# Kernel optimization log

Measured on AMD Instinct MI355X. Metric: run time of the kernel, lower is better.

## Reference

```python
import math
import jax
import jax.numpy as jnp
from jax import lax

D_MODEL = 1024
BATCH = 16
SEQ = 4096
DEPTH = 4

GRID_W = 64
CTX_LEN = 256
EPS = 1e-6
ROPE_THETA = 10000.0
Q_BLOCK = 128

BRANCH_WIDTH = D_MODEL // 2
N_BRANCH = 3
DA_HEADS = 4
DA_V_DIM = BRANCH_WIDTH // DA_HEADS
DA_QK_DIM = DA_V_DIM // 2
POOL_WINDOWS = (2, 4, 8, 16)
POOL_GROUPS = 4
POOL_GROUP = BRANCH_WIDTH // POOL_GROUPS
WA_HEAD_DIM = 64
WA_HEADS = BRANCH_WIDTH // WA_HEAD_DIM
WA_KV_HEADS = 2
WA_GROUP = WA_HEADS // WA_KV_HEADS
WA_WINDOW = 128
WA_BLOCK = 128
D_FF = ((8 * D_MODEL + 3 * 256 - 1) // (3 * 256)) * 256
IN_SPLITS = (
    DA_HEADS * 2 * DA_QK_DIM,
    DA_HEADS * 2 * DA_QK_DIM,
    DA_HEADS * DA_V_DIM,
    BRANCH_WIDTH,
    WA_HEADS * WA_HEAD_DIM,
    WA_KV_HEADS * WA_HEAD_DIM,
    WA_KV_HEADS * WA_HEAD_DIM,
    N_BRANCH * D_MODEL,
)
IN_WIDTH = (3 * DA_HEADS * 2 * DA_QK_DIM - DA_HEADS * 2 * DA_QK_DIM + DA_HEADS * DA_V_DIM
            + BRANCH_WIDTH + WA_HEADS * WA_HEAD_DIM + 2 * WA_KV_HEADS * WA_HEAD_DIM
            + N_BRANCH * D_MODEL)


def rms_norm(x, g):
    xf = x.astype(jnp.float32)
    y = xf * lax.rsqrt(jnp.mean(xf * xf, axis=-1, keepdims=True) + EPS)
    return (y * g.astype(jnp.float32)).astype(x.dtype)


def modulate(x, g, shift, scale):
    return rms_norm(x, g) * (1 + scale) + shift


def axial_rope_tables(n, dim):
    rows = n // GRID_W
    row = jnp.repeat(jnp.arange(rows, dtype=jnp.float32), GRID_W)
    col = jnp.tile(jnp.arange(GRID_W, dtype=jnp.float32), rows)
    n_freq = dim // 4
    inv = ROPE_THETA ** (-jnp.arange(n_freq, dtype=jnp.float32) / n_freq)
    ang = jnp.concatenate([row[:, None] * inv, col[:, None] * inv], axis=-1)
    return jnp.cos(ang), jnp.sin(ang)


def apply_rope(x, cos, sin):
    shp = (cos.shape[0],) + (1,) * (x.ndim - 3) + (cos.shape[1],)
    cs = cos.reshape(shp).astype(x.dtype)
    sn = sin.reshape(shp).astype(x.dtype)
    x1 = x[..., 0::2]
    x2 = x[..., 1::2]
    return jnp.stack([x1 * cs - x2 * sn, x1 * sn + x2 * cs], axis=-1).reshape(x.shape)


def split_mixer_inputs(z):
    b, n = z.shape[:2]
    parts = []
    start = 0
    for w in IN_SPLITS:
        parts.append(z[..., start:start + w])
        start += w
    qa, ka, va, u, qw, kw, vw, gates = parts
    return (qa.reshape(b, n, DA_HEADS, 2, DA_QK_DIM),
            ka.reshape(b, n, DA_HEADS, 2, DA_QK_DIM),
            va.reshape(b, n, DA_HEADS, DA_V_DIM),
            u,
            qw.reshape(b, n, WA_HEADS, WA_HEAD_DIM),
            kw.reshape(b, n, WA_KV_HEADS, WA_HEAD_DIM),
            vw.reshape(b, n, WA_KV_HEADS, WA_HEAD_DIM),
            gates)


def diff_attention(q, k, v, lam, g_sub, lam_init):
    b, nq = q.shape[:2]
    nb = nq // Q_BLOCK
    qb = q.reshape((b, nb, Q_BLOCK) + q.shape[2:]).swapaxes(0, 1)
    scale = DA_QK_DIM ** -0.5

    def one(qblk):
        s = jnp.einsum('bqhsd,bkhsd->bhsqk', qblk, k).astype(jnp.float32) * scale
        p = jax.nn.softmax(s, axis=-1)
        a = p[:, :, 0] - lam * p[:, :, 1]
        return jnp.einsum('bhqk,bkhe->bqhe', a.astype(v.dtype), v)

    o = lax.map(one, qb).swapaxes(0, 1).reshape(b, nq, DA_HEADS, DA_V_DIM)
    o = rms_norm(o, g_sub) * (1 - lam_init)
    return o.reshape(b, nq, DA_HEADS * DA_V_DIM)


def multiscale_pool(u, w_pool, pool_scale):
    b, n, _ = u.shape
    uf = u.reshape(b, n, POOL_GROUPS, POOL_GROUP).astype(jnp.float32)
    csum = jnp.concatenate([jnp.zeros((b, 1, POOL_GROUPS, POOL_GROUP), jnp.float32),
                            lax.cumsum(uf, axis=1)], axis=1)
    w = jnp.array(POOL_WINDOWS, dtype=jnp.int32)
    t = jnp.arange(n, dtype=jnp.int32)[:, None]
    lo = jnp.clip(t - w // 2, 0, n)
    hi = jnp.clip(t + w - w // 2, 0, n)
    grp = jnp.arange(POOL_GROUPS)[None, :]
    wsum = csum[:, hi, grp] - csum[:, lo, grp]
    count = (hi - lo).astype(jnp.float32)[..., None]
    pooled = (wsum / count - uf).astype(u.dtype)
    y = jnp.einsum('bngc,gcd->bngd', pooled, w_pool).reshape(b, n, BRANCH_WIDTH)
    return y * pool_scale


def sink_softmax(s, sink):
    sk = sink.astype(jnp.float32)[:, :, None, None]
    m = jnp.maximum(jnp.max(s, axis=-1, keepdims=True), sk)
    e = jnp.exp(s - m)
    return e / (jnp.sum(e, axis=-1, keepdims=True) + jnp.exp(sk - m))


def window_sink_attention(q, k, v, kc, vc, sink):
    b, n = q.shape[:2]
    nb = n // WA_BLOCK
    pad = ((0, 0), (WA_BLOCK, WA_BLOCK), (0, 0), (0, 0))
    kp = jnp.pad(k, pad)
    vp = jnp.pad(v, pad)
    qb = q.reshape(b, nb, WA_BLOCK, WA_KV_HEADS, WA_GROUP, WA_HEAD_DIM).swapaxes(0, 1)
    sink_g = sink.reshape(WA_KV_HEADS, WA_GROUP)
    scale = WA_HEAD_DIM ** -0.5
    band = 3 * WA_BLOCK
    rel = jnp.arange(band)[None, :] - WA_BLOCK - jnp.arange(WA_BLOCK)[:, None]
    band_ok = jnp.abs(rel) <= WA_WINDOW

    def one(args):
        i, qblk = args
        kb = lax.dynamic_slice_in_dim(kp, i * WA_BLOCK, band, axis=1)
        vb = lax.dynamic_slice_in_dim(vp, i * WA_BLOCK, band, axis=1)
        kpos = (i - 1) * WA_BLOCK + jnp.arange(band)
        ok = band_ok & ((kpos >= 0) & (kpos < n))[None, :]
        s_band = jnp.einsum('bqkgd,bjkd->bkgqj', qblk, kb).astype(jnp.float32) * scale
        s_band = jnp.where(ok, s_band, -jnp.inf)
        s_ctx = jnp.einsum('bqkgd,bjkd->bkgqj', qblk, kc).astype(jnp.float32) * scale
        p = sink_softmax(jnp.concatenate([s_band, s_ctx], axis=-1), sink_g)
        vv = jnp.concatenate([vb, vc], axis=1)
        return jnp.einsum('bkgqj,bjkd->bqkgd', p.astype(v.dtype), vv)

    o = lax.map(one, (jnp.arange(nb, dtype=jnp.int32), qb))
    return o.swapaxes(0, 1).reshape(b, n, WA_HEADS * WA_HEAD_DIM)


def context_sink_attention(q, k, v, sink):
    b, n = q.shape[:2]
    qg = q.reshape(b, n, WA_KV_HEADS, WA_GROUP, WA_HEAD_DIM)
    s = jnp.einsum('bqkgd,bjkd->bkgqj', qg, k).astype(jnp.float32) * WA_HEAD_DIM ** -0.5
    p = sink_softmax(s, sink.reshape(WA_KV_HEADS, WA_GROUP))
    o = jnp.einsum('bkgqj,bjkd->bqkgd', p.astype(v.dtype), v)
    return o.reshape(b, n, WA_HEADS * WA_HEAD_DIM)


def merge_branches(ya, yb, yc, gates, w_branch, w_out):
    b, n = gates.shape[:2]
    g = jax.nn.sigmoid(gates.reshape(b, n, N_BRANCH, D_MODEL))
    m = (g[:, :, 0] * (ya @ w_branch[0]) + g[:, :, 1] * (yb @ w_branch[1])
         + g[:, :, 2] * (yc @ w_branch[2]))
    return m @ w_out


def swiglu(h, w_in, w_out):
    gate, up = jnp.split(h @ w_in, 2, axis=-1)
    return (jax.nn.silu(gate) * up) @ w_out


def setup_inputs(seed: int = 0) -> dict:
    key = jax.random.key(seed)
    ks = jax.random.split(key, 17)

    def nrm(k, shape, s):
        return jax.random.normal(k, shape, jnp.float32) * s

    return {
        'x': nrm(ks[0], (BATCH, SEQ, D_MODEL), 1.0),
        'c': nrm(ks[1], (BATCH, D_MODEL), 1.0),
        'ctx': nrm(ks[2], (BATCH, CTX_LEN, D_MODEL), 1.0),
        'c_ctx': nrm(ks[3], (D_MODEL,), 1.0),
        'w_ada': nrm(ks[4], (DEPTH, D_MODEL, 6 * D_MODEL), 0.5 * D_MODEL ** -0.5),
        'b_ada': nrm(ks[5], (DEPTH, 6 * D_MODEL), 0.02),
        'norm_g': 1.0 + nrm(ks[6], (DEPTH, 4, D_MODEL), 0.02),
        'w_in': nrm(ks[7], (DEPTH, D_MODEL, IN_WIDTH), D_MODEL ** -0.5),
        'da_lambda': nrm(ks[8], (DEPTH, 4, DA_QK_DIM), 0.1),
        'da_subln_g': 1.0 + nrm(ks[9], (DEPTH, DA_V_DIM), 0.02),
        'pool_w': nrm(ks[10], (DEPTH, POOL_GROUPS, POOL_GROUP, POOL_GROUP), POOL_GROUP ** -0.5),
        'pool_scale': 1.0 + nrm(ks[11], (DEPTH, BRANCH_WIDTH), 0.02),
        'wa_sink': nrm(ks[12], (DEPTH, WA_HEADS), 0.5),
        'w_branch': nrm(ks[13], (DEPTH, N_BRANCH, BRANCH_WIDTH, D_MODEL), BRANCH_WIDTH ** -0.5),
        'w_out': nrm(ks[14], (DEPTH, D_MODEL, D_MODEL), D_MODEL ** -0.5),
        'w_ffn_in': nrm(ks[15], (DEPTH, D_MODEL, 2 * D_FF), D_MODEL ** -0.5),
        'w_ffn_out': nrm(ks[16], (DEPTH, D_FF, D_MODEL), D_FF ** -0.5),
    }


def reference(x, c, ctx, c_ctx, w_ada, b_ada, norm_g, w_in, da_lambda, da_subln_g,
              pool_w, pool_scale, wa_sink, w_branch, w_out, w_ffn_in, w_ffn_out):
    n = x.shape[1]
    cos_a, sin_a = axial_rope_tables(n, DA_QK_DIM)
    cos_w, sin_w = axial_rope_tables(n, WA_HEAD_DIM)
    xc = ctx
    for l in range(DEPTH):
        mod_x = jnp.split((jax.nn.silu(c) @ w_ada[l] + b_ada[l])[:, None, :], 6, axis=-1)
        mod_c = jnp.split((jax.nn.silu(c_ctx) @ w_ada[l] + b_ada[l])[None, None, :], 6, axis=-1)
        lam_init = 0.8 - 0.6 * math.exp(-0.3 * l)
        lp = da_lambda[l].astype(jnp.float32)
        lam = jnp.exp(jnp.sum(lp[0] * lp[1])) - jnp.exp(jnp.sum(lp[2] * lp[3])) + lam_init

        hc = modulate(xc, norm_g[l, 0], mod_c[0], mod_c[1])
        qac, kac, vac, uc, qwc, kwc, vwc, gatec = split_mixer_inputs(hc @ w_in[l])

        h = modulate(x, norm_g[l, 0], mod_x[0], mod_x[1])
        qa, ka, va, u, qw, kw, vw, gate = split_mixer_inputs(h @ w_in[l])
        qa = apply_rope(qa, cos_a, sin_a)
        ka = apply_rope(ka, cos_a, sin_a)
        qw = apply_rope(qw, cos_w, sin_w)
        kw = apply_rope(kw, cos_w, sin_w)
        ya = diff_attention(qa, jnp.concatenate([ka, kac], axis=1),
                            jnp.concatenate([va, vac], axis=1), lam, da_subln_g[l], lam_init)
        yb = multiscale_pool(u, pool_w[l], pool_scale[l])
        yc = window_sink_attention(qw, kw, vw, kwc, vwc, wa_sink[l])
        mix = merge_branches(ya, yb, yc, gate, w_branch[l], w_out[l])
        x = x + mod_x[2] * rms_norm(mix, norm_g[l, 1])
        h2 = modulate(x, norm_g[l, 2], mod_x[3], mod_x[4])
        x = x + mod_x[5] * rms_norm(swiglu(h2, w_ffn_in[l], w_ffn_out[l]), norm_g[l, 3])

        if l < DEPTH - 1:
            yac = diff_attention(qac, kac, vac, lam, da_subln_g[l], lam_init)
            ybc = multiscale_pool(uc, pool_w[l], pool_scale[l])
            ycc = context_sink_attention(qwc, kwc, vwc, wa_sink[l])
            mixc = merge_branches(yac, ybc, ycc, gatec, w_branch[l], w_out[l])
            xc = xc + mod_c[2] * rms_norm(mixc, norm_g[l, 1])
            h2c = modulate(xc, norm_g[l, 2], mod_c[3], mod_c[4])
            xc = xc + mod_c[5] * rms_norm(swiglu(h2c, w_ffn_in[l], w_ffn_out[l]), norm_g[l, 3])
    return x
```

## Files before the change

### kernel.hip

```cpp
#include <hip/hip_runtime.h>
#include <hip/hip_cooperative_groups.h>
#include <cstdio>
#include <cstdint>
namespace cg = cooperative_groups;

#define LAS __attribute__((address_space(3)))
typedef unsigned short bf16_t;
typedef short bf16x8 __attribute__((ext_vector_type(8)));
typedef short s16x4 __attribute__((ext_vector_type(4)));
typedef float f32x4 __attribute__((ext_vector_type(4)));
typedef float f32x16 __attribute__((ext_vector_type(16)));
typedef unsigned u32x4 __attribute__((ext_vector_type(4)));
typedef unsigned u32x2 __attribute__((ext_vector_type(2)));
#define DI __device__ __forceinline__
#define GAS __attribute__((address_space(1)))

constexpr int NBATCH = 16, SEQ = 4096, CTXL = 256, NB = SEQ + CTXL  , ROWS = NBATCH * NB  ;
constexpr int DM = 1024, DEPTH = 4, INW = 5888, DFF = 2816, ZLD = INW, MODW = 6 * DM, NMOD = 17;
constexpr float EPS = 1e-6f;
constexpr int ZC_QA = 0, ZC_KA = 512, ZC_VA = 1024, ZC_U = 1536, ZC_QW = 2048, ZC_KW = 2560, ZC_VW = 2688, ZC_G = 2816, ZC_M = 1024, ZC_PL = 512;
constexpr size_t MiB = 1u << 20;
constexpr size_t WS_LAM = 0, WS_TAB = 4096, WS_BAR = 128 * 1024, WS_MOD = 1 * MiB, WS_ROPE = 3 * MiB, WS_SS = 4 * MiB, WS_WB = 9 * MiB, WS_XC = 42 * MiB, WS_H = 58 * MiB, WS_Z = 194 * MiB, WS_WB2 = 976 * MiB, WS_END = 1010 * MiB;
constexpr size_t WB_IN = 0, WB_BR = (size_t)INW * DM * 2, WB_O = WB_BR + (size_t)DM * 1536 * 2, WB_FI = WB_O + (size_t)DM * DM * 2, WB_FO = WB_FI + (size_t)2 * DFF * DM * 2, WB_END = WB_FO + (size_t)DM * DFF * 2;
static_assert(WS_WB + WB_END <= WS_XC && WS_H + (size_t)ROWS * DM * 2 <= WS_Z && WS_Z + (size_t)ROWS * ZLD * 2 <= WS_WB2 && WS_WB2 + WB_END <= WS_END, "ws map");
__device__ __forceinline__ size_t wb_off(int l) { return (l & 1) ? WS_WB2 : WS_WB; }
constexpr int LDS_BYTES = 147456;

struct Args { const float* in[17]; float* out; unsigned char* ws; };
struct Cx { unsigned char* ws; float* out; const float* const* tab; int G, bx, vcu; __device__ __forceinline__ const float* inp(int i) const { return (const float*)(const GAS float*)tab[i]; } };

DI unsigned f2bf(float f) { unsigned u = __float_as_uint(f); return (u + 0x7fffu + ((u >> 16) & 1u)) >> 16; }
DI unsigned pk2(float lo, float hi) { return f2bf(lo) | (f2bf(hi) << 16); }
DI unsigned pk2c(float lo, float hi) { unsigned r; asm("v_cvt_pk_bf16_f32 %0, %1, %2" : "=v"(r) : "v"(lo), "v"(hi)); return r; }
DI float bflo(unsigned w) { return __uint_as_float(w << 16); }
DI float bfhi(unsigned w) { return __uint_as_float(w & 0xffff0000u); }
DI float wave_sum(float v) {
#pragma unroll
    for (int o = 1; o < 64; o <<= 1) v += __shfl_xor(v, o);
    return v;
}
DI float sigmoidf_(float x) { return __builtin_amdgcn_rcpf(1.f + __expf(-x)); }


#define XB_TMO      128
#define XB_XCNT(j)  (256  + 64 * (j))
#define XB_XSUB(j)  (1280 + 64 * (j))
#define XB_XGEN(j)  (2304 + 64 * (j))
#define XB_TOP      3328
#define XB_TOPGEN   3392
#define XCD_BAR_WORDS 3456
#define XB_SPIN_CAP (1u << 18)
DI unsigned xb_ld(unsigned* p)              { return __hip_atomic_load(p, __ATOMIC_RELAXED, __HIP_MEMORY_SCOPE_AGENT); }
DI unsigned xb_add(unsigned* p, unsigned v) { return __hip_atomic_fetch_add(p, v, __ATOMIC_RELAXED, __HIP_MEMORY_SCOPE_AGENT); }
DI unsigned xb_xcc_id() { return (unsigned)__builtin_amdgcn_s_getreg((3 << 11) | 20) & 0xFu; }
#define XB_SPIN(cond, bar) do { unsigned _sp = 0; while (cond) { __builtin_amdgcn_s_sleep(1); \
    if ((++_sp & 255u) == 0u) { if (xb_ld(&(bar)[XB_TMO])) break; if (_sp > XB_SPIN_CAP) { atomicAdd(&(bar)[XB_TMO], 1u); break; } } } } while (0)
DI void xcd_barrier_complete(unsigned* bar, unsigned x, unsigned& nloc, unsigned& nx) {
    const unsigned G = gridDim.x * gridDim.y * gridDim.z;
    unsigned sum, cnt, mine, sp = 0u;
    for (;;) {
        sum = 0u; cnt = 0u; mine = 0u;
#pragma unroll
        for (unsigned j = 0; j < 16; ++j) { const unsigned c = xb_ld(&bar[XB_XCNT(j)]); sum += c; cnt += (c > 0u) ? 1u : 0u; mine = (j == x) ? c : mine; }
        if (sum == G) break;
        __builtin_amdgcn_s_sleep(1);
        if ((++sp & 255u) == 0u) { if (xb_ld(&bar[XB_TMO])) break; if (sp > XB_SPIN_CAP) { atomicAdd(&bar[XB_TMO], 1u); break; } }
    }
    nloc = mine > 0u ? mine : 1u; nx = cnt > 0u ? cnt : 1u;
}
DI void xcd_barrier(unsigned* bar, volatile LAS unsigned* st) {
    asm volatile("s_waitcnt vmcnt(0)" ::: "memory");
    __syncthreads();
    if (threadIdx.x == 0) {
        const unsigned x = xb_xcc_id();
        __builtin_amdgcn_s_waitcnt(0);
        unsigned nloc = st[0], nx = st[1];
        if (nloc == 0u) { xcd_barrier_complete(bar, x, nloc, nx); st[0] = nloc; st[1] = nx; }
        const unsigned old = xb_add(&bar[XB_XSUB(x)], 1u);
        const unsigned gen = old / nloc;
        if (old + 1u == (gen + 1u) * nloc) {
            __builtin_amdgcn_fence(__ATOMIC_RELEASE, "agent");
            asm volatile("s_waitcnt vmcnt(0)" ::: "memory");
            const unsigned og = xb_add(&bar[XB_TOP], 1u);
            const unsigned tg = og / nx;
            if (og + 1u == (tg + 1u) * nx) xb_add(&bar[XB_TOPGEN], 1u);
            else XB_SPIN(xb_ld(&bar[XB_TOPGEN]) == tg, bar);
            __builtin_amdgcn_fence(__ATOMIC_ACQUIRE, "agent");
            xb_add(&bar[XB_XGEN(x)], 1u);
            asm volatile("s_waitcnt vmcnt(0)" ::: "memory");
        } else {
            XB_SPIN(xb_ld(&bar[XB_XGEN(x)]) == gen, bar);
            __builtin_amdgcn_fence(__ATOMIC_ACQUIRE, "agent");
            asm volatile("s_waitcnt vmcnt(0)" ::: "memory");
        }
    }
    __syncthreads();
}

namespace pg8 {
constexpr int BM = 256, BK = 64, HALF = 128, HTB = HALF * BK * 2, STAGE_BYTES = 8 * HTB, NXCD = 8, WGM = 8;
DI int lds_byte(int r, int c) { const int st = (r >> 4) * 2 + (c >> 5), rr = r & 15, cc = c & 31, ob = rr * 64 + cc * 2; return st * 1024 + (ob ^ (((ob >> 9) & 1) << 5)); }
DI void stage_rc(int b, int& R, int& C) { const int st = b / 1024, sb = b % 1024, swz = sb ^ (((sb >> 9) & 1) << 5); R = (st >> 1) * 16 + swz / 64; C = (st & 1) * 32 + (swz % 64) / 2; }

DI int perm32(int rho) { const int n = rho >> 4, i = rho & 15; return 8 * (i >> 2) + 4 * n + (i & 3); }

struct Unit { const char* A; const char* B; int lda2; int pm, pn, br; };

struct TileOrder {
    int nM, nN, nwg, G, c; bool rev = false;
    DI void init(int nM_, int nN_, int G_, int c_) { nM = nM_; nN = nN_; nwg = nM * nN; G = G_; c = c_; }
    DI bool tile(int i, int& pm, int& pn) const {
        const long L = (long)i * G + c; if (L >= nwg) return false;
        int wgid = (int)L; { const int q = nwg / NXCD, r = nwg % NXCD, xcd = wgid % NXCD; int off = wgid / NXCD; if (rev) off = (xcd < r ? q : q - 1) - off; wgid = (xcd < r ? xcd * (q + 1) : r * (q + 1) + (xcd - r) * q) + off; }
        const int nig = WGM * nN, gid = wgid / nig, fm = gid * WGM, gsz = (nM - fm) < WGM ? (nM - fm) : WGM;
        pm = fm + ((wgid % nig) % gsz); pn = (wgid % nig) / gsz; return true;
    }
};
struct SchedPlain {
    TileOrder T; const char* A; int lda2; const char* B; int ldb2; bool skipctx;
    DI bool next(int i, Unit& u) const { int pm, pn; if (!T.tile(i, pm, pn)) return false; if (skipctx) pm += pm >> 4;
        u.A = A + (size_t)pm * 256 * lda2; u.B = B + (size_t)pn * 256 * ldb2; u.lda2 = lda2; u.pm = pm; u.pn = pn; u.br = 0; return true; }
};
struct SchedMerge {
    TileOrder T; const char* Z; const char* H; const char* Wb; bool skipctx;
    DI bool next(int i, Unit& u) const { const int it = i / 3, br = i - 3 * it; int pm, pn; if (!T.tile(it, pm, pn)) return false; if (skipctx) pm += pm >> 4;
        u.A = Z + (size_t)pm * 256 * (ZLD * 2) + (br == 0 ? ZC_QA * 2 : (br == 1 ? ZC_PL * 2 : ZC_QW * 2)); u.lda2 = ZLD * 2;
        u.B = Wb + (size_t)pn * 256 * (1536 * 2) + br * 1024; u.pm = pm; u.pn = pn; u.br = br; return true; }
};

template <class Epi, class Sched>
DI void gemm_phase(LAS unsigned char* lds, const int lda2, const int ldb2, const int nt, const Sched& S, const Epi& E) {
    int tid_ = threadIdx.x; asm volatile("" : "+v"(tid_));
    const int tid = tid_, wid = __builtin_amdgcn_readfirstlane(tid >> 6), lane = tid & 63, wr = wid >> 2, wc = wid & 3, fr = lane & 15, fq = lane >> 4;
    int R0, C0, R1, C1; stage_rc(tid * 16, R0, C0); stage_rc(tid * 16 + 8192, R1, C1);
    const int Rb0 = (R0 & ~31) + perm32(R0 & 31), Rb1 = (R1 & ~31) + perm32(R1 & 31);
    const unsigned vB0 = (unsigned)(Rb0 * ldb2 + C0 * 2), vB1 = (unsigned)(Rb1 * ldb2 + C1 * 2);
    const size_t kstep = (size_t)(BK * 2);
    const size_t hstepB = (size_t)HALF * ldb2;
    const unsigned ldsw = (unsigned)wid * 1024u;
    const int aoff = lds_byte(wr * 64 + fr, fq * 8), boff = lds_byte(wc * 32 + fr, fq * 8);
#define PG8_SA(b, h) (((b) * 2 + (h)) * HTB)
#define PG8_SB(b, h) ((4 + (b) * 2 + (h)) * HTB)
#define PG8_STAGE(bufoff, gbase, V0, V1) do { \
        __builtin_amdgcn_global_load_lds((const unsigned*)((const char*)(gbase) + (V0)), (LAS unsigned*)(lds + (bufoff) + ldsw), 16, 0, 0); \
        __builtin_amdgcn_global_load_lds((const unsigned*)((const char*)(gbase) + (V1)), (LAS unsigned*)(lds + (bufoff) + ldsw + 8192), 16, 0, 0); } while (0)
#define PG8_LDA(dst, b, h) do { _Pragma("unroll") for (int m = 0; m < 4; ++m) _Pragma("unroll") for (int k = 0; k < 2; ++k) dst[m][k] = *(const LAS bf16x8*)(lds + PG8_SA(b, h) + aoff + m * 2048 + k * 1024); } while (0)
#define PG8_LDB(dst, b, h) do { _Pragma("unroll") for (int n = 0; n < 2; ++n) _Pragma("unroll") for (int k = 0; k < 2; ++k) dst[n][k] = *(const LAS bf16x8*)(lds + PG8_SB(b, h) + boff + n * 2048 + k * 1024); } while (0)
#define PG8_MMA(ai, bj, At, Bt) do { __builtin_amdgcn_s_setprio(1); _Pragma("unroll") for (int m = 0; m < 4; ++m) _Pragma("unroll") for (int n = 0; n < 2; ++n) _Pragma("unroll") for (int k = 0; k < 2; ++k) \
        acc[ai][bj][m][n] = __builtin_amdgcn_mfma_f32_16x16x32_bf16(Bt[n][k], At[m][k], acc[ai][bj][m][n], 0, 0, 0); __builtin_amdgcn_s_setprio(0); } while (0)
#define PG8_WAIT_V(n) asm volatile("s_waitcnt vmcnt(" #n ")" ::: "memory")
#define PG8_WAIT_L(n) asm volatile("s_waitcnt lgkmcnt(" #n ")" ::: "memory")
#define PG8_BAR __builtin_amdgcn_s_barrier()
#define PG8_SCHED __builtin_amdgcn_sched_barrier(0)
    Unit cur, nxt; int ui = 0;
    if (!S.next(0, cur)) return;
    f32x4 acc[2][2][4][2];
#pragma unroll
    for (int a = 0; a < 2; ++a)
#pragma unroll
        for (int b = 0; b < 2; ++b)
#pragma unroll
            for (int m = 0; m < 4; ++m)
#pragma unroll
                for (int n = 0; n < 2; ++n) acc[a][b][m][n] = (f32x4){0.f, 0.f, 0.f, 0.f};
    bf16x8 At[4][2], B0[2][2], B1[2][2];
    const char* cA = cur.A; const char* cB = cur.B;
    const unsigned vA0 = (unsigned)(R0 * lda2 + C0 * 2), vA1 = (unsigned)(R1 * lda2 + C1 * 2); const size_t hstepA = (size_t)HALF * lda2;
    PG8_STAGE(PG8_SB(0, 0), cB, vB0, vB1); PG8_STAGE(PG8_SB(0, 1), cB + hstepB, vB0, vB1); PG8_STAGE(PG8_SA(0, 0), cA, vA0, vA1); PG8_STAGE(PG8_SA(0, 1), cA + hstepA, vA0, vA1);
    if (wr == 1) PG8_BAR;
    PG8_WAIT_V(2); PG8_BAR;
    PG8_STAGE(PG8_SB(1, 0), cB + kstep, vB0, vB1); PG8_STAGE(PG8_SA(1, 0), cA + kstep, vA0, vA1); PG8_STAGE(PG8_SB(1, 1), cB + hstepB + kstep, vB0, vB1);
    PG8_WAIT_V(6); PG8_BAR;
    for (;;) {
        const bool has_next = S.next(ui + 1, nxt);
        const char* nA = has_next ? nxt.A : cA; const char* nB = has_next ? nxt.B : cB;
// ... 392 lines not shown
DI void transpose_item(const float* __restrict__ W, int N, bf16_t* WT, int ldt, int koff, int item, int nblk, bool ffnmap, LAS float* scr, int lane) {
    const int kb = item / nblk, nb = item % nblk, k0 = 64 * kb, n0 = 32 * nb;
#pragma unroll 8
    for (int i = 0; i < 32; ++i) { const int kk = 2 * i + (lane >> 5); scr[kk * 33 + (lane & 31)] = W[(size_t)(k0 + kk) * N + n0 + (lane & 31)]; }
    asm volatile("s_waitcnt lgkmcnt(0)" ::: "memory");
    const int c = lane & 7;
#pragma unroll
    for (int j = 0; j < 4; ++j) { const int n = (lane >> 3) + 8 * j; const LAS float* s = scr + (8 * c) * 33 + n;
        u32x4 o; o.x = pk2(s[0 * 33], s[1 * 33]); o.y = pk2(s[2 * 33], s[3 * 33]); o.z = pk2(s[4 * 33], s[5 * 33]); o.w = pk2(s[6 * 33], s[7 * 33]);
        int drow = n0 + n;
        if (ffnmap) { drow = (drow < DFF) ? ((drow >> 7) * 256 + (drow & 127)) : ((((drow - DFF) >> 7) * 256) + 128 + ((drow - DFF) & 127)); }
        *(u32x4*)(WT + (size_t)drow * ldt + koff + k0 + 8 * c) = o; }
    asm volatile("s_waitcnt lgkmcnt(0)" ::: "memory");
}

DI void conv_weights(const Cx& a, int l, LAS unsigned char* lds, int tid, int gw, int NGW, int p_lo, int p_hi) {
    const int lane = tid & 63, wave = tid >> 6;
    LAS float* scr = (LAS float*)(lds + wave * 8704);
    unsigned char* wb = a.ws + wb_off(l);
    const float* w_in = a.inp(7) + (size_t)l * DM * INW; const float* w_br = a.inp(13) + (size_t)l * 3 * 512 * DM; const float* w_o = a.inp(14) + (size_t)l * DM * DM;
    const float* w_fi = a.inp(15) + (size_t)l * DM * 2 * DFF; const float* w_fo = a.inp(16) + (size_t)l * DFF * DM;
    constexpr int I_IN = (DM / 64) * (INW / 32), I_B = (512 / 64) * (DM / 32), I_O = (DM / 64) * (DM / 32), I_FI = (DM / 64) * (2 * DFF / 32), I_FO = (DFF / 64) * (DM / 32);
    constexpr int NITEMS = I_IN + 2 * I_B + I_O + I_FI + I_FO;
    const int np = p_hi - p_lo;
    for (int jt = gw; jt < (NITEMS / 8) * np; jt += NGW) {
        const int it = (jt / np) * 8 + p_lo + jt % np; int r = it;
        if (r < I_IN) { transpose_item(w_in, INW, (bf16_t*)(wb + WB_IN), DM, 0, r, INW / 32, false, scr, lane); continue; } r -= I_IN;
        if (r < I_B) { transpose_item(w_br, DM, (bf16_t*)(wb + WB_BR), 1536, 0, r, DM / 32, false, scr, lane); continue; } r -= I_B;
        if (r < I_B) { transpose_item(w_br + (size_t)2 * 512 * DM, DM, (bf16_t*)(wb + WB_BR), 1536, 1024, r, DM / 32, false, scr, lane); continue; } r -= I_B;
        if (r < I_O) { transpose_item(w_o, DM, (bf16_t*)(wb + WB_O), DM, 0, r, DM / 32, false, scr, lane); continue; } r -= I_O;
        if (r < I_FI) { transpose_item(w_fi, 2 * DFF, (bf16_t*)(wb + WB_FI), DM, 0, r, 2 * DFF / 32, true, scr, lane); continue; } r -= I_FI;
        transpose_item(w_fo, DM, (bf16_t*)(wb + WB_FO), DFF, 0, r, DM / 32, false, scr, lane);
    }
    const float* wp = a.inp(10) + (size_t)l * 4 * 128 * 128; const float* psc = a.inp(11) + (size_t)l * 512; const float* wb1 = w_br + (size_t)512 * DM;
    bf16_t* WbT = (bf16_t*)(wb + WB_BR);
    for (int jt = gw; jt < (512 * (DM / 64) / 8) * np; jt += NGW) { const int it = (jt / np) * 8 + p_lo + jt % np;
        const int kc = it >> 4, n = (it & 15) * 64 + lane, g = kc >> 7; const float* wrow = wp + (size_t)kc * 128; const float* pss = psc + g * 128; const float* wbc = wb1 + (size_t)(g * 128) * DM + n;
        float s0 = 0.f, s1 = 0.f, s2 = 0.f, s3 = 0.f;
#pragma unroll 4
        for (int d = 0; d < 128; d += 4) {
            s0 += wrow[d] * pss[d] * wbc[(size_t)d * DM]; s1 += wrow[d + 1] * pss[d + 1] * wbc[(size_t)(d + 1) * DM];
            s2 += wrow[d + 2] * pss[d + 2] * wbc[(size_t)(d + 2) * DM]; s3 += wrow[d + 3] * pss[d + 3] * wbc[(size_t)(d + 3) * DM]; }
        WbT[(size_t)n * 1536 + 512 + kc] = (bf16_t)f2bf((s0 + s1) + (s2 + s3));
    }
}

DI void rowpass(const Cx& a, int mode, int l, int tid, int gw, int NGW) {
    const int lane = tid & 63;
    const float* MOD = (const float*)(a.ws + WS_MOD); const float* SS = (const float*)(a.ws + WS_SS); bf16_t* H = (bf16_t*)(a.ws + WS_H);
    bf16_t* XL = (bf16_t*)a.out; bf16_t* XCb = (bf16_t*)(a.ws + WS_XC); bf16_t* XA = (bf16_t*)(a.ws + WS_Z + 400 * MiB);
    const float* normg = a.inp(6); const float* xin = a.inp(0); const float* cin = a.inp(2);
    const int chunk = (ROWS + NGW - 1) / NGW; const int r0 = gw * chunk; const int r1 = (r0 + chunk < ROWS) ? r0 + chunk : ROWS;
    if (r0 >= r1) return;
    const bool lastl = (l == DEPTH - 1);
    const bool last = (mode == 2 && lastl);
    const bool skipc = (mode != 0 && lastl);
    const int l2 = (mode == 2) ? l + 1 : l; const int k2 = (mode == 1) ? 2 : 0;
    f32x4 gnv[4], g2v[4], gtv[4], shv[4], scv[4];
#pragma unroll
    for (int j = 0; j < 4; ++j) { const int c = 4 * lane + 256 * j;
        gnv[j] = (mode == 0) ? (f32x4){0.f, 0.f, 0.f, 0.f} : *(const f32x4*)(normg + ((size_t)l * 4 + (mode == 1 ? 1 : 3)) * DM + c);
        g2v[j] = last ? (f32x4){0.f, 0.f, 0.f, 0.f} : *(const f32x4*)(normg + ((size_t)l2 * 4 + k2) * DM + c);
        gtv[j] = (f32x4){0.f, 0.f, 0.f, 0.f}; shv[j] = gtv[j]; scv[j] = gtv[j]; }
    int cur_mv = -1;
    f32x4 xfc[4], xfn[4]; u32x2 xbc[4], xbn[4]; u32x2 yc[4], yn[4]; float sc_ = 0.f, sn_ = 0.f;
#define RP_XSRC(b_, n_) ((n_) < SEQ ? ((mode == 2 && lastl) ? XA : XL) + ((size_t)(b_) * SEQ + (n_)) * DM : XCb + ((size_t)(b_) * CTXL + ((n_) - SEQ)) * DM)
#define RP_XDST(b_, n_) ((n_) < SEQ ? ((mode == 1 && lastl) ? XA : XL) + ((size_t)(b_) * SEQ + (n_)) * DM : XCb + ((size_t)(b_) * CTXL + ((n_) - SEQ)) * DM)
#define RP_LOAD(row, XF, XB, Y, S_) do { const int b_ = (row) / NB, n_ = (row) - b_ * NB; \
        if (mode == 0) { const float* sp_ = (n_ < SEQ) ? xin + ((size_t)b_ * SEQ + n_) * DM : cin + ((size_t)b_ * CTXL + (n_ - SEQ)) * DM; \
            _Pragma("unroll") for (int j = 0; j < 4; ++j) XF[j] = *(const f32x4*)(sp_ + 4 * lane + 256 * j); } \
        else { const bf16_t* sp_ = RP_XSRC(b_, n_); \
            _Pragma("unroll") for (int j = 0; j < 4; ++j) { XB[j] = *(const u32x2*)(sp_ + 4 * lane + 256 * j); Y[j] = *(const u32x2*)(H + (size_t)(row) * DM + 4 * lane + 256 * j); } \
            S_ = SS[(size_t)(row) * 16 + (lane & 15)]; } } while (0)
    RP_LOAD(r0, xfc, xbc, yc, sc_);
    for (int row = r0; row < r1; ++row) {
        if (row + 1 < r1) RP_LOAD(row + 1, xfn, xbn, yn, sn_);
        const int b = row / NB, n = row - b * NB; const bool lat = n < SEQ; const int mv = lat ? b : 16;
        if (!(skipc && !lat)) {
            if (mv != cur_mv) { cur_mv = mv;
                const float* mb = MOD + ((size_t)l * NMOD + mv) * MODW; const float* mb2 = MOD + ((size_t)l2 * NMOD + mv) * MODW;
#pragma unroll
                for (int j = 0; j < 4; ++j) { const int c = 4 * lane + 256 * j;
                    if (mode != 0) gtv[j] = *(const f32x4*)(mb + (mode == 1 ? 2 * DM : 5 * DM) + c);
                    if (!last) { shv[j] = *(const f32x4*)(mb2 + (mode == 1 ? 3 * DM : 0) + c); scv[j] = *(const f32x4*)(mb2 + (mode == 1 ? 4 * DM : DM) + c); } } }
            f32x4 v[4];
            if (mode == 0) {
#pragma unroll
                for (int j = 0; j < 4; ++j) v[j] = xfc[j];
            } else {
                float ss = sc_;
                ss += __shfl_xor(ss, 1); ss += __shfl_xor(ss, 2); ss += __shfl_xor(ss, 4); ss += __shfl_xor(ss, 8);
                const float rstd = rsqrtf(ss * (1.f / DM) + EPS);
#pragma unroll
                for (int j = 0; j < 4; ++j) { f32x4 y, x; y[0] = bflo(yc[j].x); y[1] = bfhi(yc[j].x); y[2] = bflo(yc[j].y); y[3] = bfhi(yc[j].y);
                    x[0] = bflo(xbc[j].x); x[1] = bfhi(xbc[j].x); x[2] = bflo(xbc[j].y); x[3] = bfhi(xbc[j].y);
                    v[j] = x + gtv[j] * (y * rstd * gnv[j]); }
            }
            if (last) {
                float* op = a.out + ((size_t)b * SEQ + n) * DM;
#pragma unroll
                for (int j = 0; j < 4; ++j) *(f32x4*)(op + 4 * lane + 256 * j) = v[j];
            } else {
                bf16_t* xp = RP_XDST(b, n);
#pragma unroll
                for (int j = 0; j < 4; ++j) { u32x2 w; w.x = pk2c(v[j][0], v[j][1]); w.y = pk2c(v[j][2], v[j][3]); *(u32x2*)(xp + 4 * lane + 256 * j) = w; }
                float s2 = 0.f;
#pragma unroll
                for (int j = 0; j < 4; ++j) s2 += (v[j][0] * v[j][0] + v[j][1] * v[j][1]) + (v[j][2] * v[j][2] + v[j][3] * v[j][3]);
                const float rinv = rsqrtf(wave_sum(s2) * (1.f / DM) + EPS);
#pragma unroll
                for (int j = 0; j < 4; ++j) { const f32x4 h = v[j] * rinv * g2v[j] * (1.f + scv[j]) + shv[j]; u32x2 w; w.x = pk2c(h[0], h[1]); w.y = pk2c(h[2], h[3]);
                    *(u32x2*)(H + (size_t)row * DM + 4 * lane + 256 * j) = w; }
            }
        }
#pragma unroll
        for (int j = 0; j < 4; ++j) { xfc[j] = xfn[j]; xbc[j] = xbn[j]; yc[j] = yn[j]; }
        sc_ = sn_;
    }
#undef RP_XSRC
#undef RP_XDST
#undef RP_LOAD
}

DI void da_unit(const Cx& a, LAS unsigned char* lds, int l, int u, int N_DA_L) {
    int tid_ = threadIdx.x; asm volatile("" : "+v"(tid_));
    const int tid = tid_, lane = tid & 63, wave = tid >> 6, r32 = lane & 31, hi = lane >> 5;
    bf16_t* Z = (bf16_t*)(a.ws + WS_Z); bf16_t* H = (bf16_t*)(a.ws + WS_H);
    const float lam = ((const float*)(a.ws + WS_LAM))[l]; const float lam_init = 0.8f - 0.6f * expf(-0.3f * (float)l);
    int b, h, qb;
    if (u < N_DA_L) { b = u >> 6; h = (u >> 4) & 3; qb = u & 15; } else { const int c = u - N_DA_L; b = c >> 2; h = c & 3; qb = 16; }
    const bf16_t* Zb = Z + (size_t)b * NB * ZLD;
    const int q0 = qb * 256 + wave * 32;
    att::TileList tl; tl.a0 = (qb < 16) ? 0 : 64; tl.na = (qb < 16) ? 68 : 4; tl.b0 = 0; tl.nb = 0;
    float* stash = (float*)((unsigned char*)H + ((size_t)a.bx * 256 + wave * 32) * (DM * 2) + 1024);
    f32x16 o[4]; float lsum; float rli[16];
    att::attn_pass_pipe(lds, Zb, (size_t)q0 * ZLD + ZC_QA + h * 128, ZC_KA + h * 128, ZC_VA + h * 128, tl.a0, tl.na, o, lsum);
    att::row_rcp(lds, lsum, rli);
#pragma unroll
    for (int r = 0; r < 16; ++r)
#pragma unroll
        for (int d = 0; d < 4; ++d) stash[att::crow(r, hi) * 512 + d * 32 + r32] = o[d][r] * rli[r];
    att::attn_pass_pipe(lds, Zb, (size_t)q0 * ZLD + ZC_QA + h * 128 + 64, ZC_KA + h * 128 + 64, ZC_VA + h * 128, tl.a0, tl.na, o, lsum);
    att::row_rcp(lds, lsum, rli);
    const float* gsub = a.inp(9) + l * 128; const float g0 = gsub[r32], g1 = gsub[32 + r32], g2 = gsub[64 + r32], g3 = gsub[96 + r32]; const float post = 1.f - lam_init;
#pragma unroll
    for (int r = 0; r < 16; ++r) { const int rr = att::crow(r, hi); float v[4]; float sq = 0.f;
#pragma unroll
        for (int d = 0; d < 4; ++d) { v[d] = stash[rr * 512 + d * 32 + r32] - lam * (o[d][r] * rli[r]); sq += v[d] * v[d]; }
        sq += __shfl_xor(sq, 1); sq += __shfl_xor(sq, 2); sq += __shfl_xor(sq, 4); sq += __shfl_xor(sq, 8); sq += __shfl_xor(sq, 16);
        const float rn = rsqrtf(sq * (1.f / 128.f) + EPS) * post;
        bf16_t* op = Z + ((size_t)b * NB + q0 + rr) * ZLD + ZC_QA + h * 128 + r32;
        op[0] = (bf16_t)f2bf(v[0] * rn * g0); op[32] = (bf16_t)f2bf(v[1] * rn * g1); op[64] = (bf16_t)f2bf(v[2] * rn * g2); op[96] = (bf16_t)f2bf(v[3] * rn * g3); }
}
DI void wa_unit(const Cx& a, LAS unsigned char* lds, int l, int c, int NJ) {
    int tid_ = threadIdx.x; asm volatile("" : "+v"(tid_));
    const int tid = tid_, lane = tid & 63, wave = tid >> 6, r32 = lane & 31, hi = lane >> 5;
    bf16_t* Z = (bf16_t*)(a.ws + WS_Z);
    const int b = c / (2 * NJ), rem = c - b * (2 * NJ), kvh = rem / NJ, jq = rem - kvh * NJ;
    const bf16_t* Zb = Z + (size_t)b * NB * ZLD;
    const int head = kvh * 4 + (wave >> 1), q0 = jq * 64 + (wave & 1) * 32;
    att::TileList tl; tl.a0 = 64; tl.na = 4;
    if (jq < 64) { const int lo = jq - 2 < 0 ? 0 : jq - 2, hi_t = jq + 2 > 63 ? 63 : jq + 2; tl.b0 = lo; tl.nb = hi_t - lo + 1; } else { tl.b0 = 0; tl.nb = 0; }
    const float sink = a.inp(12)[l * 8 + head];
    f32x16 o[2]; float lsum; float rli[16];
    att::attn_pass<64, true>(lds, Zb, (size_t)q0 * ZLD + ZC_QW + head * 64, ZC_KW + kvh * 64, ZC_VW + kvh * 64, tl, jq, q0, sink * (1.f / att::SCALE), 1.f, o, lsum);
    att::row_rcp(lds, lsum, rli);
#pragma unroll
    for (int r = 0; r < 16; ++r) { bf16_t* op = Z + ((size_t)b * NB + q0 + att::crow(r, hi)) * ZLD + ZC_QW + head * 64 + r32;
        op[0] = (bf16_t)f2bf(o[0][r] * rli[r]); op[32] = (bf16_t)f2bf(o[1][r] * rli[r]); }
}
DI void pool_rows(const Cx& a, int l, int tid, int gw, int NGW) {
    const int lane = tid & 63;
    bf16_t* Z = (bf16_t*)(a.ws + WS_Z);
    const int chunk = (ROWS + NGW - 1) / NGW; const int r0 = gw * chunk; const int r1 = (r0 + chunk < ROWS) ? r0 + chunk : ROWS;
    if (r0 >= r1) return;
    const int g = lane >> 4, hw = 1 << g;
    const bf16_t* ucol = Z + ZC_U + lane * 8;
    float sum[8];
#pragma unroll
    for (int e = 0; e < 8; ++e) sum[e] = 0.f;
#define PL_LOAD(row, WA_, WR_, WS_) do { const int b_ = (row) / NB, n_ = (row) - b_ * NB; const bool lat_ = n_ < SEQ; const int t_ = lat_ ? n_ : n_ - SEQ, ns_ = lat_ ? SEQ : CTXL; const int rb_ = (row) - t_; \
        int ja_ = t_ + hw - 1; ja_ = ja_ < ns_ ? ja_ : ns_ - 1; int jr_ = t_ - 1 - hw; jr_ = jr_ < 0 ? 0 : jr_; \
        WA_ = *(const u32x4*)(ucol + (size_t)(rb_ + ja_) * ZLD); WR_ = *(const u32x4*)(ucol + (size_t)(rb_ + jr_) * ZLD); WS_ = *(const u32x4*)(ucol + (size_t)(row) * ZLD); } while (0)
#define PL_ACC(W, F) do { sum[0] += (F) * bflo(W.x); sum[1] += (F) * bfhi(W.x); sum[2] += (F) * bflo(W.y); sum[3] += (F) * bfhi(W.y); sum[4] += (F) * bflo(W.z); sum[5] += (F) * bfhi(W.z); sum[6] += (F) * bflo(W.w); sum[7] += (F) * bfhi(W.w); } while (0)
    u32x4 wa, wr, ws_, na, nr, ns;
    PL_LOAD(r0, wa, wr, ws_);
    bool need_init = true;
    for (int row = r0; row < r1; ++row) {
        if (row + 1 < r1) PL_LOAD(row + 1, na, nr, ns);
        const int b = row / NB, n = row - b * NB; const bool lat = n < SEQ; const int t = lat ? n : n - SEQ, nseq = lat ? SEQ : CTXL; const int rbase = row - t;
        if (l == DEPTH - 1 && !lat) { need_init = true; }
        else {
            const int lo = t - hw < 0 ? 0 : t - hw, hi_ = t + hw > nseq ? nseq : t + hw;
            if (need_init || t == 0) {
                need_init = false;
#pragma unroll
                for (int e = 0; e < 8; ++e) sum[e] = 0.f;
                u32x4 w[16];
#pragma unroll
                for (int jj = 0; jj < 16; ++jj) { int j = lo + jj; j = j < hi_ ? j : hi_ - 1; w[jj] = *(const u32x4*)(ucol + (size_t)(rbase + j) * ZLD); }
#pragma unroll
                for (int jj = 0; jj < 16; ++jj) { const float f = (lo + jj < hi_) ? 1.f : 0.f; PL_ACC(w[jj], f); }
            } else {
                const float fa = (t + hw - 1 < nseq) ? 1.f : 0.f, fr = (t - 1 - hw >= 0) ? -1.f : 0.f;
                PL_ACC(wa, fa); PL_ACC(wr, fr);
            }
            const float ic = 1.f / (float)(hi_ - lo);
            u32x4 o; o.x = pk2c(sum[0] * ic - bflo(ws_.x), sum[1] * ic - bfhi(ws_.x)); o.y = pk2c(sum[2] * ic - bflo(ws_.y), sum[3] * ic - bfhi(ws_.y));
            o.z = pk2c(sum[4] * ic - bflo(ws_.z), sum[5] * ic - bfhi(ws_.z)); o.w = pk2c(sum[6] * ic - bflo(ws_.w), sum[7] * ic - bfhi(ws_.w));
            *(u32x4*)(Z + (size_t)row * ZLD + ZC_PL + lane * 8) = o;
        }
        wa = na; wr = nr; ws_ = ns;
    }
#undef PL_LOAD
#undef PL_ACC
}

DI Cx make_cx(const Args& a0) {
    Cx c; GAS unsigned char* w = (GAS unsigned char*)a0.ws; GAS float* o = (GAS float*)a0.out; int G = gridDim.x, bx = blockIdx.x;
    asm volatile("" : "+s"(w), "+s"(o), "+s"(G), "+s"(bx));
    c.ws = (unsigned char*)w; c.out = (float*)o; c.G = G; c.bx = bx; c.vcu = (G % 8 == 0) ? (bx % 8) * (G / 8) + bx / 8 : bx;
    c.tab = (const float* const*)(c.ws + WS_TAB) + bx * 32;
    return c;
}
DI void phase0(const Cx& a, LAS unsigned char* lds) {
    int tid_ = threadIdx.x; asm volatile("" : "+v"(tid_));
    const int tid = tid_, lane = tid & 63, wave = tid >> 6, G = a.G, bx = a.bx;
    const int gw = a.vcu * 8 + wave, NGW = G * 8, gtid = bx * 512 + tid, NGT = G * 512;
    float* MOD = (float*)(a.ws + WS_MOD); float* ROPE = (float*)(a.ws + WS_ROPE); float* LAM = (float*)(a.ws + WS_LAM);
    LAS float* sl = (LAS float*)lds;
    LAS float* red = (LAS float*)(lds + 17 * 1024 * 4);
    const float* cvec = a.inp(1); const float* cctx = a.inp(3); const float* wada = a.inp(4); const float* bada = a.inp(5);
    bool filled = false;
    for (int it = bx; it < DEPTH * 96; it += G) {
        if (!filled) { for (int i = tid; i < NMOD * DM; i += 512) { const int v = i >> 10, k = i & 1023; const float c = (v < 16) ? cvec[v * DM + k] : cctx[k]; sl[i] = c * sigmoidf_(c); } filled = true; __syncthreads(); }
        const int l = it / 96, cb = it % 96, col = cb * 64 + lane;
        const float* wa = wada + (size_t)l * DM * MODW + col;
        float acc[NMOD];
#pragma unroll
        for (int v = 0; v < NMOD; ++v) acc[v] = 0.f;
        for (int k = wave * 128; k < wave * 128 + 128; k += 4) {
            const float w0 = wa[(size_t)k * MODW], w1 = wa[(size_t)(k + 1) * MODW], w2 = wa[(size_t)(k + 2) * MODW], w3 = wa[(size_t)(k + 3) * MODW];
#pragma unroll
            for (int v = 0; v < NMOD; ++v) { const f32x4 s = *(const LAS f32x4*)(sl + v * DM + k); acc[v] += (s[0] * w0 + s[1] * w1) + (s[2] * w2 + s[3] * w3); }
        }
#pragma unroll
        for (int v = 0; v < NMOD; ++v) red[(wave * NMOD + v) * 64 + lane] = acc[v];
        __syncthreads();
        for (int i = tid; i < NMOD * 64; i += 512) { const int v = i >> 6, ln = i & 63; float s = bada[(size_t)l * MODW + cb * 64 + ln];
#pragma unroll
            for (int w = 0; w < 8; ++w) s += red[(w * NMOD + v) * 64 + ln];
            MOD[((size_t)l * NMOD + v) * MODW + cb * 64 + ln] = s; }
        __syncthreads();
    }
    __syncthreads();
    for (int i = gtid; i < SEQ * 32; i += NGT) { const int n = i >> 5, f = i & 31; const float pos = (f < 16) ? (float)(n >> 6) : (float)(n & 63);
        const float inv = exp2f(-(float)(f & 15) * (13.287712379549449f / 16.f)); const float ang = pos * inv; ROPE[2 * i] = __cosf(ang); ROPE[2 * i + 1] = __sinf(ang); }
    if (bx == 0 && tid < DEPTH) { const float* lp = a.inp(8) + tid * 256; float s01 = 0.f, s23 = 0.f;
        for (int i = 0; i < 64; ++i) { s01 += lp[i] * lp[64 + i]; s23 += lp[128 + i] * lp[192 + i]; }
        LAM[tid] = __expf(s01) - __expf(s23) + (0.8f - 0.6f * __expf(-0.3f * (float)tid)); }
    conv_weights(a, 0, lds, tid, gw, NGW, 0, 8);
}
DI void phase_rows(const Cx& a, int mode, int l) { int tid_ = threadIdx.x; asm volatile("" : "+v"(tid_)); rowpass(a, mode, l, tid_, a.vcu * 8 + (tid_ >> 6), a.G * 8); }
DI void phase_conv(const Cx& a, int l, LAS unsigned char* lds, int p_lo, int p_hi) { int tid_ = threadIdx.x; asm volatile("" : "+v"(tid_));
    const int first = (a.G == 256) ? 64 : 0; if (a.bx < first) return;
    conv_weights(a, l, lds, tid_, (a.bx - first) * 8 + (tid_ >> 6), (a.G - first) * 8, p_lo, p_hi); }
DI void phase_attn(const Cx& a, LAS unsigned char* lds, int l) {
    constexpr int N_DA_L = NBATCH * 4 * 16, N_DA = NBATCH * 4 * 17, N_WA = NBATCH * 2 * 68;
    const bool lastl = (l == DEPTH - 1);
    for (int u = a.vcu; u < (lastl ? N_DA_L : N_DA); u += a.G) da_unit(a, lds, l, u, N_DA_L);
    const int NJ = lastl ? 64 : 68;
    for (int u = a.vcu; u < NBATCH * 2 * NJ; u += a.G) wa_unit(a, lds, l, u, NJ);
}
DI void phase_pool(const Cx& a, int l) { int tid_ = threadIdx.x; asm volatile("" : "+v"(tid_)); pool_rows(a, l, tid_, a.vcu * 8 + (tid_ >> 6), a.G * 8); }
DI void phase_g1(const Cx& a, LAS unsigned char* lds, int l) {
    pg8::SchedPlain S; S.skipctx = false; S.T.init(ROWS / 256, INW / 256, a.G, a.bx); S.A = (const char*)(a.ws + WS_H); S.lda2 = DM * 2; S.B = (const char*)(a.ws + wb_off(l) + WB_IN); S.ldb2 = DM * 2;
    { int tid_ = threadIdx.x; asm volatile("" : "+v"(tid_)); const float* R = (const float*)(a.ws + WS_ROPE); LAS float* T = (LAS float*)(lds + 131072 + 1024);
      for (int e = tid_; e < 64 * 16; e += 512) { const int pos = e >> 4, f = e & 15; T[2 * e] = R[((size_t)pos * 32 + 16 + f) * 2]; T[2 * e + 1] = R[((size_t)pos * 32 + 16 + f) * 2 + 1]; }
      __syncthreads(); }
    pg8::EpiIn E{(bf16_t*)(a.ws + WS_Z), (const LAS float*)(lds + 131072 + 1024)}; pg8::gemm_phase(lds, DM * 2, DM * 2, DM / 64, S, E); }
DI void phase_g2(const Cx& a, LAS unsigned char* lds, int l) {
    pg8::SchedMerge S; S.skipctx = (l == DEPTH - 1); S.T.init(S.skipctx ? 256 : ROWS / 256, DM / 256, a.G, a.bx); S.Z = (const char*)(a.ws + WS_Z); S.H = (const char*)(a.ws + WS_H); S.Wb = (const char*)(a.ws + wb_off(l) + WB_BR);
    pg8::EpiMerge E{(bf16_t*)(a.ws + WS_Z)}; pg8::gemm_phase(lds, ZLD * 2, 1536 * 2, 512 / 64, S, E); }
DI void phase_g3(const Cx& a, LAS unsigned char* lds, int l) {
    pg8::SchedPlain S; S.skipctx = (l == DEPTH - 1); S.T.init(S.skipctx ? 256 : ROWS / 256, DM / 256, a.G, a.bx); S.A = (const char*)(a.ws + WS_Z + ZC_M * 2); S.lda2 = ZLD * 2; S.B = (const char*)(a.ws + wb_off(l) + WB_O); S.ldb2 = DM * 2;
    pg8::EpiOut E{(bf16_t*)(a.ws + WS_H), (float*)(a.ws + WS_SS)}; pg8::gemm_phase(lds, ZLD * 2, DM * 2, DM / 64, S, E); }
DI void phase_g4(const Cx& a, LAS unsigned char* lds, int l) {
    pg8::SchedPlain S; S.skipctx = (l == DEPTH - 1); S.T.init(S.skipctx ? 256 : ROWS / 256, 2 * DFF / 256, a.G, a.bx); S.A = (const char*)(a.ws + WS_H); S.lda2 = DM * 2; S.B = (const char*)(a.ws + wb_off(l) + WB_FI); S.ldb2 = DM * 2;
    pg8::EpiFfn E{(bf16_t*)(a.ws + WS_Z)}; pg8::gemm_phase(lds, DM * 2, DM * 2, DM / 64, S, E); }
DI void phase_g5(const Cx& a, LAS unsigned char* lds, int l) {
    pg8::SchedPlain S; S.skipctx = (l == DEPTH - 1); S.T.init(S.skipctx ? 256 : ROWS / 256, DM / 256, a.G, a.bx); S.T.rev = true; S.A = (const char*)(a.ws + WS_Z); S.lda2 = DFF * 2; S.B = (const char*)(a.ws + wb_off(l) + WB_FO); S.ldb2 = DFF * 2;
    pg8::EpiOut E{(bf16_t*)(a.ws + WS_H), (float*)(a.ws + WS_SS)}; pg8::gemm_phase(lds, DFF * 2, DFF * 2, DFF / 64, S, E); }

#ifndef PHM
#define PHM 0xFFFF
#endif
__global__ void __launch_bounds__(512, 2) fwd_kernel(Args a0) {
    extern __shared__ __attribute__((aligned(16))) unsigned char lds_raw[];
    LAS unsigned char* lds = (LAS unsigned char*)lds_raw;
    cg::grid_group grid = cg::this_grid();
    if (threadIdx.x == 0) {
        const float** t = (const float**)(a0.ws + WS_TAB) + blockIdx.x * 32;
        t[0] = a0.in[0]; t[1] = a0.in[1]; t[2] = a0.in[2]; t[3] = a0.in[3]; t[4] = a0.in[4]; t[5] = a0.in[5]; t[6] = a0.in[6]; t[7] = a0.in[7]; t[8] = a0.in[8];
        t[9] = a0.in[9]; t[10] = a0.in[10]; t[11] = a0.in[11]; t[12] = a0.in[12]; t[13] = a0.in[13]; t[14] = a0.in[14]; t[15] = a0.in[15]; t[16] = a0.in[16];
        __threadfence();
    }
    __syncthreads();
    volatile LAS unsigned* xst = (volatile LAS unsigned*)(lds + 131072 + 64);
    if (threadIdx.x < 2) xst[threadIdx.x] = 0u;
    if (blockIdx.x == 0) { unsigned* bw = (unsigned*)(a0.ws + WS_BAR); for (int i = threadIdx.x; i < XCD_BAR_WORDS; i += 512) bw[i] = 0u; }
    if (PHM & 1) { const Cx a = make_cx(a0); phase0(a, lds); }
    grid.sync();
    if (threadIdx.x == 0) (void)xb_add((unsigned*)(a0.ws + WS_BAR) + XB_XCNT(xb_xcc_id()), 1u);
#define GSYNC() xcd_barrier((unsigned*)(a0.ws + WS_BAR), xst)
    if (PHM & 2) { const Cx a = make_cx(a0); phase_rows(a, 0, 0); }
    GSYNC();
#pragma unroll 1
    for (int l = 0; l < DEPTH; ++l) {
        if (PHM & 4) { const Cx a = make_cx(a0); phase_g1(a, lds, l); }
        GSYNC();
        if (PHM & 8) { const Cx a = make_cx(a0); phase_attn(a, lds, l); }
        GSYNC();
        if (PHM & 2048) { const Cx a = make_cx(a0); phase_pool(a, l); }
        GSYNC();
        if (PHM & 16) { const Cx a = make_cx(a0); phase_g2(a, lds, l); if (l + 1 < DEPTH) phase_conv(a, l + 1, lds, 0, 5); }
        GSYNC();
        if (PHM & 32) { const Cx a = make_cx(a0); phase_g3(a, lds, l); }
        GSYNC();
        if (PHM & 64) { const Cx a = make_cx(a0); phase_rows(a, 1, l); }
        GSYNC();
        if (PHM & 128) { const Cx a = make_cx(a0); phase_g4(a, lds, l); }
        GSYNC();
        if (PHM & 256) { const Cx a = make_cx(a0); phase_g5(a, lds, l); if (l + 1 < DEPTH) phase_conv(a, l + 1, lds, 5, 8); }
        GSYNC();
        if (PHM & 512) { const Cx a = make_cx(a0); phase_rows(a, 2, l); }
        if (l + 1 < DEPTH) GSYNC();
    }
}

extern "C" void kernel_launch(void* const* d_in, const int* in_sizes, int n_in, void* d_out, int out_size, void* d_ws, size_t ws_size, hipStream_t stream) {
    static int grid = 0;
    if (grid == 0) {
        if (n_in != 17 || out_size != NBATCH * SEQ * DM || ws_size < WS_END) { fprintf(stderr, "kernel_launch: unexpected shapes (n_in %d out %d ws %zu, need ws >= %zu)\n", n_in, out_size, ws_size, (size_t)WS_END); grid = -1; return; }
        int dev = 0, cus = 0, per = 0;
        hipGetDevice(&dev); hipDeviceGetAttribute(&cus, hipDeviceAttributeMultiprocessorCount, dev);
        if (hipFuncSetAttribute((const void*)fwd_kernel, hipFuncAttributeMaxDynamicSharedMemorySize, LDS_BYTES) != hipSuccess) { fprintf(stderr, "kernel_launch: hipFuncSetAttribute failed\n"); grid = -1; return; }
        hipOccupancyMaxActiveBlocksPerMultiprocessor(&per, (const void*)fwd_kernel, 512, LDS_BYTES);
        (void)hipGetLastError();
        if (per < 1) { fprintf(stderr, "kernel_launch: occupancy query says %d blocks per CU\n", per); per = 1; }
        grid = cus;
        if (grid > 256) grid = 256;
    }
    if (grid < 0) return;
    Args a{};
    for (int i = 0; i < 17; ++i) a.in[i] = (const float*)d_in[i];
    a.out = (float*)d_out; a.ws = (unsigned char*)d_ws;
    void* args[] = {&a};
    hipError_t e = hipLaunchCooperativeKernel((const void*)fwd_kernel, dim3(grid), dim3(512), args, LDS_BYTES, stream);
    if (e != hipSuccess) fprintf(stderr, "kernel_launch: cooperative launch failed: %s (grid %d)\n", hipGetErrorString(e), grid);
}
```

Measured before the change: 15.51 ms.

## Balance attention phase with atomic work queue for tail units

Main latent DA units stay statically strided across blocks. Windowed-attention units are split: the first 7*G are assigned statically, and the rest, plus the context DA and context-sink WA units, are pulled from a per-layer global atomic counter. Each block prefetches its next index through LDS slots guarded by __syncthreads. The aim is to even out load imbalance between blocks at the end of the attention phase. The cost is one atomic plus two block barriers per dynamic unit, and the per-layer counters must be zeroed before use.

```diff
diff --git a/kernel.hip b/kernel.hip
--- a/kernel.hip
+++ b/kernel.hip
@@ -20,7 +20,7 @@
 constexpr float EPS = 1e-6f;
 constexpr int ZC_QA = 0, ZC_KA = 512, ZC_VA = 1024, ZC_U = 1536, ZC_QW = 2048, ZC_KW = 2560, ZC_VW = 2688, ZC_G = 2816, ZC_M = 1024, ZC_PL = 512;
 constexpr size_t MiB = 1u << 20;
-constexpr size_t WS_LAM = 0, WS_TAB = 4096, WS_BAR = 128 * 1024, WS_MOD = 1 * MiB, WS_ROPE = 3 * MiB, WS_SS = 4 * MiB, WS_WB = 9 * MiB, WS_XC = 42 * MiB, WS_H = 58 * MiB, WS_Z = 194 * MiB, WS_WB2 = 976 * MiB, WS_END = 1010 * MiB;
+constexpr size_t WS_LAM = 0, WS_TAB = 4096, WS_BAR = 128 * 1024, WS_QCTR = 192 * 1024, WS_MOD = 1 * MiB, WS_ROPE = 3 * MiB, WS_SS = 4 * MiB, WS_WB = 9 * MiB, WS_XC = 42 * MiB, WS_H = 58 * MiB, WS_Z = 194 * MiB, WS_WB2 = 976 * MiB, WS_END = 1010 * MiB;
 constexpr size_t WB_IN = 0, WB_BR = (size_t)INW * DM * 2, WB_O = WB_BR + (size_t)DM * 1536 * 2, WB_FI = WB_O + (size_t)DM * DM * 2, WB_FO = WB_FI + (size_t)2 * DFF * DM * 2, WB_END = WB_FO + (size_t)DM * DFF * 2;
 static_assert(WS_WB + WB_END <= WS_XC && WS_H + (size_t)ROWS * DM * 2 <= WS_Z && WS_Z + (size_t)ROWS * ZLD * 2 <= WS_WB2 && WS_WB2 + WB_END <= WS_END, "ws map");
 __device__ __forceinline__ size_t wb_off(int l) { return (l & 1) ? WS_WB2 : WS_WB; }
@@ -719,11 +719,10 @@
         bf16_t* op = Z + ((size_t)b * NB + q0 + rr) * ZLD + ZC_QA + h * 128 + r32;
         op[0] = (bf16_t)f2bf(v[0] * rn * g0); op[32] = (bf16_t)f2bf(v[1] * rn * g1); op[64] = (bf16_t)f2bf(v[2] * rn * g2); op[96] = (bf16_t)f2bf(v[3] * rn * g3); }
 }
-DI void wa_unit(const Cx& a, LAS unsigned char* lds, int l, int c, int NJ) {
+DI void wa_unit(const Cx& a, LAS unsigned char* lds, int l, int b, int kvh, int jq) {
     int tid_ = threadIdx.x; asm volatile("" : "+v"(tid_));
     const int tid = tid_, lane = tid & 63, wave = tid >> 6, r32 = lane & 31, hi = lane >> 5;
     bf16_t* Z = (bf16_t*)(a.ws + WS_Z);
-    const int b = c / (2 * NJ), rem = c - b * (2 * NJ), kvh = rem / NJ, jq = rem - kvh * NJ;
     const bf16_t* Zb = Z + (size_t)b * NB * ZLD;
     const int head = kvh * 4 + (wave >> 1), q0 = jq * 64 + (wave & 1) * 32;
     att::TileList tl; tl.a0 = 64; tl.na = 4;
@@ -833,11 +832,28 @@
     const int first = (a.G == 256) ? 64 : 0; if (a.bx < first) return;
     conv_weights(a, l, lds, tid_, (a.bx - first) * 8 + (tid_ >> 6), (a.G - first) * 8, p_lo, p_hi); }
 DI void phase_attn(const Cx& a, LAS unsigned char* lds, int l) {
-    constexpr int N_DA_L = NBATCH * 4 * 16, N_DA = NBATCH * 4 * 17, N_WA = NBATCH * 2 * 68;
+    constexpr int N_DA_L = NBATCH * 4 * 16;
     const bool lastl = (l == DEPTH - 1);
-    for (int u = a.vcu; u < (lastl ? N_DA_L : N_DA); u += a.G) da_unit(a, lds, l, u, N_DA_L);
-    const int NJ = lastl ? 64 : 68;
-    for (int u = a.vcu; u < NBATCH * 2 * NJ; u += a.G) wa_unit(a, lds, l, u, NJ);
+    for (int u = a.vcu; u < N_DA_L; u += a.G) da_unit(a, lds, l, u, N_DA_L);
+    const int nstat = 7 * a.G;
+    for (int w = a.vcu; w < nstat && w < 2048; w += a.G) wa_unit(a, lds, l, w >> 7, (w >> 6) & 1, w & 63);
+    const int nDAc = lastl ? 0 : 64, nWL = (2048 > nstat) ? 2048 - nstat : 0, nWS = lastl ? 0 : 128, total = nDAc + nWL + nWS;
+    unsigned* head = (unsigned*)(a.ws + WS_QCTR) + l * 64;
+    volatile LAS unsigned* slot = (volatile LAS unsigned*)(lds + 131072 + 128);
+    int tid_ = threadIdx.x; asm volatile("" : "+v"(tid_));
+    unsigned nxt = 0u;
+    if (tid_ == 0) nxt = __hip_atomic_fetch_add(head, 1u, __ATOMIC_RELAXED, __HIP_MEMORY_SCOPE_AGENT);
+    for (;;) {
+        __syncthreads();
+        if (tid_ == 0) *slot = nxt;
+        __syncthreads();
+        const int idx = (int)*slot;
+        if (idx >= total) break;
+        if (tid_ == 0) nxt = __hip_atomic_fetch_add(head, 1u, __ATOMIC_RELAXED, __HIP_MEMORY_SCOPE_AGENT);
+        if (idx < nDAc) da_unit(a, lds, l, N_DA_L + idx, N_DA_L);
+        else if (idx < nDAc + nWL) { const int w = nstat + (idx - nDAc); wa_unit(a, lds, l, w >> 7, (w >> 6) & 1, w & 63); }
+        else { const int s_ = idx - nDAc - nWL; wa_unit(a, lds, l, s_ >> 3, (s_ >> 2) & 1, 64 + (s_ & 3)); }
+    }
 }
 DI void phase_pool(const Cx& a, int l) { int tid_ = threadIdx.x; asm volatile("" : "+v"(tid_)); pool_rows(a, l, tid_, a.vcu * 8 + (tid_ >> 6), a.G * 8); }
 DI void phase_g1(const Cx& a, LAS unsigned char* lds, int l) {
@@ -876,6 +892,7 @@
     volatile LAS unsigned* xst = (volatile LAS unsigned*)(lds + 131072 + 64);
     if (threadIdx.x < 2) xst[threadIdx.x] = 0u;
     if (blockIdx.x == 0) { unsigned* bw = (unsigned*)(a0.ws + WS_BAR); for (int i = threadIdx.x; i < XCD_BAR_WORDS; i += 512) bw[i] = 0u; }
+    if (blockIdx.x == 0 && threadIdx.x < DEPTH) ((unsigned*)(a0.ws + WS_QCTR))[threadIdx.x * 64] = 0u;
     if (PHM & 1) { const Cx a = make_cx(a0); phase0(a, lds); }
     grid.sync();
     if (threadIdx.x == 0) (void)xb_add((unsigned*)(a0.ws + WS_BAR) + XB_XCNT(xb_xcc_id()), 1u);
```

New measurement: 15.49 ms. Within noise of the previous version (-0.1%).
